# Kernel tuning notes

Measured on AMD Instinct MI355X. Metric: run time of the kernel, lower is better.

## Reference

```python
import jax, jax.numpy as jnp
from jax import lax


D_MODEL = 1024
BATCH = 8
SEQ = 2048
DEPTH = 2

N_MEM = 256
RWKV_HEADS = 8
RWKV_HEAD_DIM = 64
RWKV_W = RWKV_HEADS * RWKV_HEAD_DIM
W_LORA = 64
A_LORA = 64
G_LORA = 128
RWKV_IN = 3 * RWKV_W + W_LORA + A_LORA + G_LORA
RWKV_LN_EPS = RWKV_HEAD_DIM * 1e-5
LRU_BLOCKS = 8
LRU_W = 512
LRU_BLOCK_DIM = LRU_W // LRU_BLOCKS
CONV_WIDTH = 4
LRU_C = 8.0
MLA_HEADS = 8
MLA_NOPE = 64
MLA_ROPE = 32
MLA_QK = MLA_NOPE + MLA_ROPE
MLA_V = 64
Q_RANK = 256
KV_RANK = 128
ROPE_THETA = 10000.0
Q_BLOCK = 128
N_BRANCH = 3
BRANCH_W = 512
XA_HEADS = 4
XA_HEAD_DIM = 128
XA_W = XA_HEADS * XA_HEAD_DIM
D_FF = -(-8 * D_MODEL // (3 * 256)) * 256
LRU_OFF = RWKV_IN
MLA_OFF = LRU_OFF + 2 * LRU_W
GATE_OFF = MLA_OFF + Q_RANK + KV_RANK + MLA_ROPE
D_IN = GATE_OFF + N_BRANCH * D_MODEL


def rms_norm(x, g, eps=1e-6):
    xf = x.astype(jnp.float32)
    y = xf * lax.rsqrt(jnp.mean(xf * xf, axis=-1, keepdims=True) + eps)
    return (y * g.astype(jnp.float32)).astype(x.dtype)


def rope(x, cos, sin):
    x1, x2 = jnp.split(x, 2, axis=-1)
    return jnp.concatenate([x1 * cos - x2 * sin, x2 * cos + x1 * sin], axis=-1)


def token_shift(p):
    return jnp.pad(p, ((0, 0), (1, 0), (0, 0)))[:, :-1]


def rwkv7_scan(r, w, k, v, kk, kka):
    B, S, H, N = r.shape

    def step(state, inp):
        r_t, w_t, k_t, v_t, kk_t, kka_t = inp
        sa = jnp.einsum('bhvk,bhk->bhv', state, kk_t)
        state = (state * w_t[:, :, None, :] - sa[..., None] * kka_t[:, :, None, :]
                 + v_t[..., None] * k_t[:, :, None, :])
        return state, jnp.einsum('bhvk,bhk->bhv', state, r_t)

    xs = tuple(jnp.swapaxes(t, 0, 1) for t in (r, w, k, v, kk, kka))
    s0 = jnp.zeros((B, H, N, N), jnp.float32)
    _, ys = lax.scan(step, s0, xs)
    return jnp.swapaxes(ys, 0, 1)


def rwkv7_mix(p, mu, w0, w_up, a0, a_up, g_up, k_k, k_a, r_k, ln_g, ln_b):
    B, S, _ = p.shape
    p = p + (token_shift(p) - p) * mu
    o1, o2, o3 = RWKV_W, 2 * RWKV_W, 3 * RWKV_W
    r, k, v, wd, ad, gd = jnp.split(p, [o1, o2, o3, o3 + W_LORA, o3 + W_LORA + A_LORA], axis=-1)
    w_raw = -jax.nn.softplus(-(w0 + jnp.tanh(wd) @ w_up).astype(jnp.float32)) - 0.5
    decay = jnp.exp(-jnp.exp(w_raw))
    a = jax.nn.sigmoid(a0 + ad @ a_up)
    g = jax.nn.sigmoid(gd) @ g_up
    heads = lambda t: t.reshape(B, S, RWKV_HEADS, RWKV_HEAD_DIM)
    kk = heads(k * k_k).astype(jnp.float32)
    kk = kk / jnp.maximum(jnp.sqrt(jnp.sum(kk * kk, axis=-1, keepdims=True)), 1e-12)
    k = k * (1.0 + (a - 1.0) * k_a)
    r, k, v, decay, a = heads(r), heads(k), heads(v), heads(decay), heads(a)
    y = rwkv7_scan(r, decay, k, v, kk, kk * a)
    mean = jnp.mean(y, axis=-1, keepdims=True)
    var = jnp.mean(jnp.square(y - mean), axis=-1, keepdims=True)
    y = ((y - mean) * lax.rsqrt(var + RWKV_LN_EPS)).reshape(B, S, RWKV_W) * ln_g + ln_b
    bonus = jnp.sum(r * k * r_k, axis=-1, keepdims=True) * v
    y = y + bonus.reshape(B, S, RWKV_W)
    return (y * g).astype(p.dtype)


def _lin_combine(e1, e2):
    a1, b1 = e1
    a2, b2 = e2
    return a1 * a2, a2 * b1 + b2


def rglru_mix(xb, gb, conv_w, conv_b, wa, ba, wx, bx, lam):
    B, S, _ = xb.shape
    xc = lax.conv_general_dilated(xb, conv_w[:, None, :].astype(xb.dtype), window_strides=(1,),
                                  padding=[(CONV_WIDTH - 1, 0)],
                                  dimension_numbers=('NWC', 'WIO', 'NWC'),
                                  feature_group_count=LRU_W) + conv_b
    xh = xc.reshape(B, S, LRU_BLOCKS, LRU_BLOCK_DIM)
    r = jax.nn.sigmoid(jnp.einsum('bsni,nij->bsnj', xh, wa).reshape(B, S, LRU_W) + ba)
    i = jax.nn.sigmoid(jnp.einsum('bsni,nij->bsnj', xh, wx).reshape(B, S, LRU_W) + bx)
    log_a = -LRU_C * r.astype(jnp.float32) * jax.nn.softplus(-lam.astype(jnp.float32))
    a = jnp.exp(log_a)
    u = jnp.sqrt(-jnp.expm1(2.0 * log_a)) * (i * xc)
    _, h = lax.associative_scan(_lin_combine, (a, u), axis=1)
    return (h * jax.nn.gelu(gb)).astype(xb.dtype)


def causal_attention(q, k, v):
    B, S, H, Dk = q.shape
    nb = S // Q_BLOCK
    scale = Dk ** -0.5
    qb = q.reshape(B, nb, Q_BLOCK, H, Dk).transpose(1, 0, 2, 3, 4)
    kpos = jnp.arange(S)

    def block(args):
        qi, bi = args
        qpos = bi * Q_BLOCK + jnp.arange(Q_BLOCK)
        s = jnp.einsum('bqhd,bkhd->bhqk', qi, k, preferred_element_type=jnp.float32) * scale
        s = jnp.where(kpos[None, :] <= qpos[:, None], s, -jnp.inf)
        pr = jax.nn.softmax(s, axis=-1)
        return jnp.einsum('bhqk,bkhd->bqhd', pr.astype(v.dtype), v)

    o = lax.map(block, (qb, jnp.arange(nb)))
    return o.transpose(1, 0, 2, 3, 4).reshape(B, S, H, v.shape[-1])


def mla_mix(cq, ckv, kr, cos, sin, q_norm, w_uq, kv_norm, w_ukv, q_gain, k_gain):
    B, S, _ = cq.shape
    q = (rms_norm(cq, q_norm) @ w_uq).reshape(B, S, MLA_HEADS, MLA_QK)
    kv = (rms_norm(ckv, kv_norm) @ w_ukv).reshape(B, S, MLA_HEADS, MLA_NOPE + MLA_V)
    k_nope, v = jnp.split(kv, [MLA_NOPE], axis=-1)
    k = jnp.concatenate([k_nope, jnp.broadcast_to(kr[:, :, None, :], (B, S, MLA_HEADS, MLA_ROPE))], axis=-1)
    q = rms_norm(q, q_gain)
    k = rms_norm(k, k_gain)
    q = jnp.concatenate([q[..., :MLA_NOPE], rope(q[..., MLA_NOPE:], cos, sin).astype(q.dtype)], axis=-1)
    k = jnp.concatenate([k[..., :MLA_NOPE], rope(k[..., MLA_NOPE:], cos, sin).astype(k.dtype)], axis=-1)
    return causal_attention(q, k, v).reshape(B, S, MLA_HEADS * MLA_V)


def memory_xattn(h, m, w_q, w_kv, q_gain, k_gain, w_o):
    B, S, _ = h.shape
    M = m.shape[1]
    q = rms_norm((h @ w_q).reshape(B, S, XA_HEADS, XA_HEAD_DIM), q_gain)
    kv = (m @ w_kv).reshape(B, M, XA_HEADS, 2 * XA_HEAD_DIM)
    k, v = jnp.split(kv, 2, axis=-1)
    k = rms_norm(k, k_gain)
    s = jnp.einsum('bqhd,bkhd->bhqk', q, k, preferred_element_type=jnp.float32) * XA_HEAD_DIM ** -0.5
    pr = jax.nn.softmax(s, axis=-1)
    o = jnp.einsum('bhqk,bkhd->bqhd', pr.astype(v.dtype), v).reshape(B, S, XA_W)
    return o @ w_o


def swiglu(h, w1, w3, w2):
    return (jax.nn.silu(h @ w1) * (h @ w3)) @ w2


def setup_inputs(seed: int = 0) -> dict:
    key = jax.random.key(seed)
    ks = iter(jax.random.split(key, 64))

    def nrm(shape, scale):
        return jax.random.normal(next(ks), shape, jnp.float32) * scale

    def gain(shape):
        return 1.0 + nrm(shape, 0.1)

    L, D = DEPTH, D_MODEL
    x = nrm((BATCH, SEQ, D), 1.0)
    mem = nrm((BATCH, N_MEM, D), 1.0)
    positions = (jnp.arange(SEQ, dtype=jnp.int32)[None, :]
                 + jax.random.randint(next(ks), (BATCH, 1), 0, 4096, dtype=jnp.int32))
    a_c = jax.random.uniform(next(ks), (L, LRU_W), jnp.float32, 0.9, 0.999)
    a_base = a_c ** (1.0 / LRU_C)
    lru_lambda = jnp.log(a_base) - jnp.log1p(-a_base)
    return {
        'x': x,
        'mem': mem,
        'positions': positions,
        'norm_mix': gain((L, D)),
        'norm_xattn': gain((L, D)),
        'norm_mem': gain((L, D)),
        'norm_ffn': gain((L, D)),
        'w_in': nrm((L, D, D_IN), D ** -0.5),
        'b_gate': nrm((L, N_BRANCH * D), 0.1),
        'rwkv_mu': jax.random.uniform(next(ks), (L, RWKV_IN), jnp.float32),
        'rwkv_w0': nrm((L, RWKV_W), 0.5) - 0.5,
        'rwkv_w_up': nrm((L, W_LORA, RWKV_W), 0.1),
        'rwkv_a0': nrm((L, RWKV_W), 0.5),
        'rwkv_a_up': nrm((L, A_LORA, RWKV_W), A_LORA ** -0.5),
        'rwkv_g_up': nrm((L, G_LORA, RWKV_W), G_LORA ** -0.5),
        'rwkv_k_k': gain((L, RWKV_W)),
        'rwkv_k_a': gain((L, RWKV_W)),
        'rwkv_r_k': nrm((L, RWKV_HEADS, RWKV_HEAD_DIM), 0.1),
        'rwkv_ln_g': gain((L, RWKV_W)),
        'rwkv_ln_b': nrm((L, RWKV_W), 0.01),
        'lru_conv_w': nrm((L, CONV_WIDTH, LRU_W), CONV_WIDTH ** -0.5),
        'lru_conv_b': nrm((L, LRU_W), 0.01),
        'lru_wa': nrm((L, LRU_BLOCKS, LRU_BLOCK_DIM, LRU_BLOCK_DIM), LRU_BLOCK_DIM ** -0.5),
        'lru_ba': nrm((L, LRU_W), 0.01),
        'lru_wx': nrm((L, LRU_BLOCKS, LRU_BLOCK_DIM, LRU_BLOCK_DIM), LRU_BLOCK_DIM ** -0.5),
        'lru_bx': nrm((L, LRU_W), 0.01),
        'lru_lambda': lru_lambda,
        'mla_q_norm': gain((L, Q_RANK)),
        'mla_w_uq': nrm((L, Q_RANK, MLA_HEADS * MLA_QK), Q_RANK ** -0.5),
        'mla_kv_norm': gain((L, KV_RANK)),
        'mla_w_ukv': nrm((L, KV_RANK, MLA_HEADS * (MLA_NOPE + MLA_V)), KV_RANK ** -0.5),
        'mla_q_gain': gain((L, MLA_QK)),
        'mla_k_gain': gain((L, MLA_QK)),
        'w_branch': nrm((L, N_BRANCH, BRANCH_W, D), BRANCH_W ** -0.5),
        'w_out': nrm((L, D, D), D ** -0.5),
        'xa_w_q': nrm((L, D, XA_W), D ** -0.5),
        'xa_w_kv': nrm((L, D, 2 * XA_W), D ** -0.5),
        'xa_q_gain': gain((L, XA_HEAD_DIM)),
        'xa_k_gain': gain((L, XA_HEAD_DIM)),
        'xa_w_o': nrm((L, XA_W, D), XA_W ** -0.5),
        'ffn_w1': nrm((L, D, D_FF), D ** -0.5),
        'ffn_w3': nrm((L, D, D_FF), D ** -0.5),
        'ffn_w2': nrm((L, D_FF, D), D_FF ** -0.5),
    }


def reference(x, mem, positions, norm_mix, norm_xattn, norm_mem, norm_ffn, w_in, b_gate,
              rwkv_mu, rwkv_w0, rwkv_w_up, rwkv_a0, rwkv_a_up, rwkv_g_up, rwkv_k_k, rwkv_k_a,
              rwkv_r_k, rwkv_ln_g, rwkv_ln_b, lru_conv_w, lru_conv_b, lru_wa, lru_ba, lru_wx,
              lru_bx, lru_lambda, mla_q_norm, mla_w_uq, mla_kv_norm, mla_w_ukv, mla_q_gain,
              mla_k_gain, w_branch, w_out, xa_w_q, xa_w_kv, xa_q_gain, xa_k_gain, xa_w_o,
              ffn_w1, ffn_w3, ffn_w2):
    B, S, _ = x.shape
    inv_freq = ROPE_THETA ** (-jnp.arange(0, MLA_ROPE, 2, dtype=jnp.float32) / MLA_ROPE)
    ang = positions.astype(jnp.float32)[..., None] * inv_freq
    cos = jnp.cos(ang)[:, :, None, :]
    sin = jnp.sin(ang)[:, :, None, :]
    for l in range(DEPTH):
        h = rms_norm(x, norm_mix[l])
        p = h @ w_in[l]
        y_a = rwkv7_mix(p[..., :RWKV_IN], rwkv_mu[l], rwkv_w0[l], rwkv_w_up[l], rwkv_a0[l],
                        rwkv_a_up[l], rwkv_g_up[l], rwkv_k_k[l], rwkv_k_a[l], rwkv_r_k[l],
# ... rest of the reference not shown
```

## Files before the change

### kernel.hip

```cpp
#include <hip/hip_runtime.h>
#include <cstdio>
#include <cstdint>

#define LAS __attribute__((address_space(3)))
#define GAS __attribute__((address_space(1)))
typedef unsigned short bf16;
typedef short bf16x8 __attribute__((ext_vector_type(8)));
typedef float f32x4 __attribute__((ext_vector_type(4)));
typedef float f32x2 __attribute__((ext_vector_type(2)));
typedef unsigned u32x4 __attribute__((ext_vector_type(4)));
typedef unsigned u32x2 __attribute__((ext_vector_type(2)));

__device__ __forceinline__ unsigned f2bf(float f) { unsigned u = __builtin_bit_cast(unsigned, f); return (u + 0x7fffu + ((u >> 16) & 1u)) >> 16; }
typedef __bf16 bf16x2_t __attribute__((ext_vector_type(2)));
__device__ __forceinline__ unsigned pk2(float lo, float hi) { const f32x2 v = {lo, hi}; const bf16x2_t b = __builtin_convertvector(v, bf16x2_t); return __builtin_bit_cast(unsigned, b); }
__device__ __forceinline__ float bf2f(bf16 b) { return __builtin_bit_cast(float, (unsigned)b << 16); }
__device__ __forceinline__ float bflo(unsigned u) { return __builtin_bit_cast(float, u << 16); }
__device__ __forceinline__ float bfhi(unsigned u) { return __builtin_bit_cast(float, u & 0xffff0000u); }
__device__ __forceinline__ u32x4 pk8(f32x4 a, f32x4 b) { u32x4 w; w.x = pk2(a.x, a.y); w.y = pk2(a.z, a.w); w.z = pk2(b.x, b.y); w.w = pk2(b.z, b.w); return w; }
__device__ __forceinline__ float sigmoidf_(float x) { return 1.f / (1.f + __expf(-x)); }
__device__ __forceinline__ float fsig(float x) { return __builtin_amdgcn_rcpf(1.f + __builtin_amdgcn_exp2f(-1.4426950408889634f * x)); }
__device__ __forceinline__ int mk_tid(int wid_s) { int t = wid_s * 64 + (int)__builtin_amdgcn_mbcnt_hi(~0u, __builtin_amdgcn_mbcnt_lo(~0u, 0u)); asm volatile("" : "+v"(t)); return t; }
#define LBAR() asm volatile("s_waitcnt lgkmcnt(0)\n\ts_barrier" ::: "memory")
__device__ __forceinline__ float wave_sum(float v) {
// ... 421 lines not shown
        float psum = 0.f;
#pragma unroll
        for (int k4 = 0; k4 < 4; ++k4)
#pragma unroll
            for (int r = 0; r < 4; ++r) { const float pv = __builtin_amdgcn_exp2f(sT[k4][r] - mnew); sT[k4][r] = pv; psum += pv; }
        lsum = lsum * alpha + psum;
#pragma unroll
        for (int d = 0; d < NDT; ++d) oT[d] *= alpha;
#pragma unroll
        for (int kc = 0; kc < 2; ++kc) {
            const bf16x8 pb = __builtin_bit_cast(bf16x8, pk8(sT[2 * kc], sT[2 * kc + 1]));
#pragma unroll
            for (int d = 0; d < NDT; ++d) { const unsigned char* vp = Vs + (16 * d + j) * VS + (32 * kc + 4 * g) * 2;
                const u32x2 lo = *(const u32x2*)vp, hi = *(const u32x2*)(vp + 32); u32x4 w; w.x = lo.x; w.y = lo.y; w.z = hi.x; w.w = hi.y;
                oT[d] = __builtin_amdgcn_mfma_f32_16x16x32_bf16(__builtin_bit_cast(bf16x8, w), pb, oT[d], 0, 0, 0); }
        }
    }
#undef ATT_PREFETCH
    lsum += __shfl_xor(lsum, 16); lsum += __shfl_xor(lsum, 32);
    const float inv = 1.f / lsum;
#pragma unroll
    for (int d = 0; d < NDT; ++d) { u32x2 w; w.x = pk2(oT[d][0] * inv, oT[d][1] * inv); w.y = pk2(oT[d][2] * inv, oT[d][3] * inv);
        *(GAS u32x2*)(Ob + (size_t)qrow * ldo + 16 * d + 4 * g) = w; }
}

__device__ __forceinline__ void lora_act_rows(int wid_s, KP p_, int l, int r) {
    KP p = p_; asm volatile("" : "+s"(p));
    unsigned char* ws = p->ws;
    const int tid_ = mk_tid(wid_s);
    const int tid = tid_;
    const bf16* P = (const bf16*)(ws + R_P); bf16* Awa = (bf16*)(ws + WS_Y) + (size_t)r * TH * 1536 + 1024; bf16* Ag = (bf16*)(ws + WS_AG);
    const float* mu = p->in[I_MU] + l * 1792 + 1536;
    const int sub = tid & 31, j0 = sub * 8;
    f32x4 m0 = *(const f32x4*)(mu + j0), m1 = *(const f32x4*)(mu + j0 + 4);
    for (int row = blockIdx.x * 16 + (tid >> 5); row < TH; row += gridDim.x * 16) {
        const u32x4 cw = *(const u32x4*)(P + (size_t)row * NP + 1536 + j0);
        u32x4 pw = {0u, 0u, 0u, 0u}; if ((row & 2047) != 0) pw = *(const u32x4*)(P + (size_t)(row - 1) * NP + 1536 + j0);
        float c[8] = {bflo(cw.x), bfhi(cw.x), bflo(cw.y), bfhi(cw.y), bflo(cw.z), bfhi(cw.z), bflo(cw.w), bfhi(cw.w)};
        const float q[8] = {bflo(pw.x), bfhi(pw.x), bflo(pw.y), bfhi(pw.y), bflo(pw.z), bfhi(pw.z), bflo(pw.w), bfhi(pw.w)};
        const float mm[8] = {m0.x, m0.y, m0.z, m0.w, m1.x, m1.y, m1.z, m1.w};
#pragma unroll
        for (int e = 0; e < 8; ++e) { float v = c[e] + (q[e] - c[e]) * mm[e];
            if (j0 < 64) v = 2.f * fsig(2.f * v) - 1.f;
            else if (j0 >= 128) v = fsig(v);
            c[e] = v; }
        u32x4 o; o.x = pk2(c[0], c[1]); o.y = pk2(c[2], c[3]); o.z = pk2(c[4], c[5]); o.w = pk2(c[6], c[7]);
        if (j0 < 128) *(u32x4*)(Awa + (size_t)row * 1536 + j0) = o; else *(u32x4*)(Ag + (size_t)row * 128 + (j0 - 128)) = o;
    }
}
__device__ __forceinline__ void si_build_tile(int wid_s, KP p_, int l, int r, int tile) {
    KP p = p_; asm volatile("" : "+s"(p));
    unsigned char* ws = p->ws;
    const int tid_ = mk_tid(wid_s);
    const int tid = tid_, lane = tid & 63, wv = tid >> 6;
    const GAS bf16* P = (const GAS bf16*)(ws + R_P); GAS bf16* SI = (GAS bf16*)(ws + R_SI); const GAS bf16* LW = (const GAS bf16*)(ws + WS_Y) + (size_t)r * TH * 1536;
    const float* mu = p->in[I_MU] + l * 1792;
    const int row0 = tile * 32;
    const int c = tid, h = wv;
    const float w0c = p->in[I_W0][l * 512 + c], a0c = p->in[I_A0][l * 512 + c], kkc = p->in[I_KK][l * 512 + c], kac = p->in[I_KA][l * 512 + c];
    const float mur = mu[c], muk = mu[512 + c], muv = mu[1024 + c];
#pragma unroll 4
    for (int t = 0; t < 32; ++t) {
        const int row = row0 + t; const bool first = (row & 2047) == 0;
        const GAS bf16* pr = P + (size_t)row * NP; const GAS bf16* pp = pr - NP;
        const float rc = bf2f(pr[c]), kc = bf2f(pr[512 + c]), vc = bf2f(pr[1024 + c]);
        const float rp = first ? 0.f : bf2f(pp[c]), kp = first ? 0.f : bf2f(pp[512 + c]), vp = first ? 0.f : bf2f(pp[1024 + c]);
        const float wl = bf2f(LW[(size_t)row * 1536 + c]), al = bf2f(LW[(size_t)row * 1536 + 512 + c]);
        const float rr = rc + (rp - rc) * mur, k = kc + (kp - kc) * muk, v = vc + (vp - vc) * muv;
        const float om = 1.f - __expf(-0.6065306597126334f * fsig(w0c + wl));
        const float a = fsig(a0c + al);
        const float kkr = k * kkc; const float ss = wave_sum(kkr * kkr); const float kk = kkr / fmaxf(sqrtf(ss), 1e-12f);
        const float k2 = k * (1.f + (a - 1.f) * kac);
        GAS bf16* o = SI + ((size_t)((row >> 11) * 8 + h) * 2048 + (row & 2047)) * 384 + lane;
        o[0] = (bf16)f2bf(rr); o[64] = (bf16)f2bf(om); o[128] = (bf16)f2bf(k2); o[192] = (bf16)f2bf(kk); o[256] = (bf16)f2bf(kk * a); o[320] = (bf16)f2bf(v);
    }
}

template <int CTRL> __device__ __forceinline__ float dppf(float x) { return __builtin_bit_cast(float, __builtin_amdgcn_update_dpp(0, __builtin_bit_cast(int, x), CTRL, 0xF, 0xF, true)); }
__device__ __forceinline__ float allreduce16(float x) { x += dppf<0xB1>(x); x += dppf<0x4E>(x); x += dppf<0x141>(x); x += dppf<0x140>(x); return x; }
template <int MODE>
__device__ __forceinline__ void rwkv_scan_unit(int wid_s, const bf16* SIbh_, bf16* Yb_, int ystride, int quarter, float* ldsf) {
    const int tid_ = mk_tid(wid_s);
    const GAS bf16* SIbh = (const GAS bf16*)SIbh_; GAS bf16* Yb = (GAS bf16*)Yb_;
    const int tid = tid_, lane = tid & 63, wv = tid >> 6;
    float* PYb = ldsf + 2 * (16 * 384);
    u32x4 pre[4][2];
#pragma unroll
    for (int d = 0; d < 4; ++d) { pre[d][0] = *(const GAS u32x4*)(SIbh + (size_t)d * (16 * 384) + (size_t)tid * 8);
        pre[d][1] = (u32x4){0u, 0u, 0u, 0u}; if (tid < 256) pre[d][1] = *(const GAS u32x4*)(SIbh + (size_t)d * (16 * 384) + (size_t)(tid + 512) * 8); }
    f32x2 Sa = {0.f, 0.f}, Sb = {0.f, 0.f};
    const int rowl = quarter * 16 + (wv & 3) * 4 + (lane >> 4), c4 = (lane & 15) * 4;
    LBAR();
    for (int ch0 = 0; ch0 < 132; ch0 += 4) {
#pragma unroll
      for (int jj = 0; jj < 4; ++jj) {
        const int ch = ch0 + jj;
        if (ch > 128) break;
        float* B = ldsf + (ch & 1) * (16 * 384);
        if (ch < 128) {
            { float* d = B + tid * 8; const u32x4 w = pre[jj][0];
              *(f32x4*)d = (f32x4){bflo(w.x), bfhi(w.x), bflo(w.y), bfhi(w.y)}; *(f32x4*)(d + 4) = (f32x4){bflo(w.z), bfhi(w.z), bflo(w.w), bfhi(w.w)}; }
            if (tid < 256) { float* d = B + (tid + 512) * 8; const u32x4 w = pre[jj][1];
              *(f32x4*)d = (f32x4){bflo(w.x), bfhi(w.x), bflo(w.y), bfhi(w.y)}; *(f32x4*)(d + 4) = (f32x4){bflo(w.z), bfhi(w.z), bflo(w.w), bfhi(w.w)}; }
            if (ch + 4 < 128) { pre[jj][0] = *(const GAS u32x4*)(SIbh + (size_t)(ch + 4) * (16 * 384) + (size_t)tid * 8);
                if (tid < 256) pre[jj][1] = *(const GAS u32x4*)(SIbh + (size_t)(ch + 4) * (16 * 384) + (size_t)(tid + 512) * 8); }
        }
        LBAR();
        if (wv < 4) {
            if (ch < 128) {
                float* PY = PYb + (ch & 1) * (16 * 256) + wv * 64 + lane;
                const float* q = B;
                f32x4 r4 = *(const f32x4*)(q + c4), om4 = *(const f32x4*)(q + 64 + c4), k4 = *(const f32x4*)(q + 128 + c4), kk4 = *(const f32x4*)(q + 192 + c4), ka4 = *(const f32x4*)(q + 256 + c4);
                float v = q[320 + rowl];
#pragma unroll
                for (int s = 0; s < 16; ++s) {
                    const float* qn = B + ((MODE & 2) ? 0 : ((s + 1) & 15)) * 384;
                    const f32x4 nr4 = *(const f32x4*)(qn + c4), nom4 = *(const f32x4*)(qn + 64 + c4), nk4 = *(const f32x4*)(qn + 128 + c4), nkk4 = *(const f32x4*)(qn + 192 + c4), nka4 = *(const f32x4*)(qn + 256 + c4);
                    const float nv = qn[320 + rowl];
                    const f32x2 pa = Sa * (f32x2){kk4.x, kk4.y} + Sb * (f32x2){kk4.z, kk4.w};
                    const float sa = (MODE & 1) ? (pa.x + pa.y) : allreduce16(pa.x + pa.y);
                    Sa = Sa - Sa * (f32x2){om4.x, om4.y} + (f32x2){k4.x, k4.y} * v; Sb = Sb - Sb * (f32x2){om4.z, om4.w} + (f32x2){k4.z, k4.w} * v;
                    Sa = Sa - (f32x2){ka4.x, ka4.y} * sa; Sb = Sb - (f32x2){ka4.z, ka4.w} * sa;
                    const f32x2 py = Sa * (f32x2){r4.x, r4.y} + Sb * (f32x2){r4.z, r4.w};
                    PY[s * 256] = py.x + py.y;
                    r4 = nr4; om4 = nom4; k4 = nk4; kk4 = nkk4; ka4 = nka4; v = nv;
                }
            }
        } else if (ch > 0) {
            const int hw = wv - 4, s = lane >> 2, rr = lane & 3;
            const float* src = PYb + ((ch - 1) & 1) * (16 * 256) + s * 256 + hw * 64 + rr * 16;
            const f32x4 a = *(const f32x4*)src, b = *(const f32x4*)(src + 4), c = *(const f32x4*)(src + 8), d = *(const f32x4*)(src + 12);
            const float y = ((a.x + a.y) + (a.z + a.w)) + ((b.x + b.y) + (b.z + b.w)) + ((c.x + c.y) + (c.z + c.w)) + ((d.x + d.y) + (d.z + d.w));
            Yb[(size_t)((ch - 1) * 16 + s) * ystride + quarter * 16 + hw * 4 + rr] = (bf16)f2bf(y);
        }
      }
    }
    LBAR();
}

__device__ __forceinline__ void rwkv_post_tile(int wid_s, KP p_, int l, int r, int tile, int dummy) {
    KP p = p_; asm volatile("" : "+s"(p));
    unsigned char* ws = p->ws;
    const int tid_ = mk_tid(wid_s);
    const int tid = tid_, lane = tid & 63, wv = tid >> 6;
    const GAS bf16* P = (const GAS bf16*)(ws + R_P); const GAS bf16* SI = (const GAS bf16*)(ws + R_SI); GAS bf16* Y = (GAS bf16*)(ws + WS_Y) + (size_t)r * TH * 1536;
    const int row0 = tile * 32;
    const int c = tid, h = wv;
    const float rkc = p->in[I_RK][l * 512 + c], lng = p->in[I_LNG][l * 512 + c], lnb = p->in[I_LNB][l * 512 + c];
#pragma unroll 4
    for (int t = 0; t < 32; ++t) {
        const int row = row0 + t;
        const GAS bf16* si = SI + ((size_t)((row >> 11) * 8 + h) * 2048 + (row & 2047)) * 384 + lane;
        const float rr = bf2f(si[0]), k2 = bf2f(si[128]), v = bf2f(si[320]);
        const float gg = bf2f(P[(size_t)row * NP + c]);
        GAS bf16* yp = Y + (size_t)row * 1536 + c;
        const float y = bf2f(*yp);
        const float mean = wave_sum(y) * (1.f / 64.f); const float d = y - mean; const float var = wave_sum(d * d) * (1.f / 64.f);
        const float yn = d * rsqrtf(var + 64e-5f) * lng + lnb;
        const float bonus = wave_sum(rr * k2 * rkc) * v;
        if (dummy) yp = (GAS bf16*)(ws + R_P) + (size_t)row * NP + 600 + c;
        *yp = (bf16)f2bf((yn + bonus) * gg);
    }
}

__device__ __forceinline__ float gelu_tanh(float x) { const float u = 0.7978845608028654f * (x + 0.044715f * x * x * x); return x * fsig(2.f * u); }
__device__ __forceinline__ void lru_unit(int wid_s, KP p_, int l, int r, int bl, int n, float* ldsf) {
    KP p = p_; asm volatile("" : "+s"(p));
    unsigned char* ws = p->ws;
    const int tid_ = mk_tid(wid_s);
    const int tid = tid_, lane = tid & 63, wv = tid >> 6, g = lane >> 4, j = lane & 15;
    const GAS bf16* P = (const GAS bf16*)(ws + R_P) + (size_t)bl * 2048 * NP; GAS bf16* Yb = (GAS bf16*)(ws + WS_Y) + ((size_t)(r * 4 + bl) * 2048) * 1536 + 512;
    const int cg_ = n * 64 + lane;
    float* s_xc = ldsf;
    float* s_a = ldsf + 8192;
    float* s_u = ldsf + 16384;
    float* s_AH = ldsf + 24576;
    unsigned char* s_xb16 = (unsigned char*)ldsf + 102400;
    unsigned char* s_wt16 = (unsigned char*)ldsf + 120832;
    LBAR();
    for (int e = tid; e < 8192; e += 512) { const int jj = e >> 6, ii = e & 63;
        const float w = (jj < 64) ? p->in[I_WA][((size_t)l * 8 + n) * 4096 + ii * 64 + jj] : p->in[I_WX][((size_t)l * 8 + n) * 4096 + ii * 64 + (jj - 64)];
        *(bf16*)(s_wt16 + (jj * 72 + ii) * 2) = (bf16)f2bf(w); }
    const float cw0 = p->in[I_CW][(l * 4 + 0) * 512 + cg_], cw1 = p->in[I_CW][(l * 4 + 1) * 512 + cg_], cw2 = p->in[I_CW][(l * 4 + 2) * 512 + cg_], cw3 = p->in[I_CW][(l * 4 + 3) * 512 + cg_];
    const float cb = p->in[I_CB][l * 512 + cg_];
    float ba4[4], bx4[4], sp4[4];
#pragma unroll
    for (int n4 = 0; n4 < 4; ++n4) { const int c = n * 64 + 16 * n4 + j; ba4[n4] = p->in[I_BA][l * 512 + c]; bx4[n4] = p->in[I_BX][l * 512 + c];
        sp4[n4] = -8.f * 1.4426950408889634f * log1pf(__expf(-p->in[I_LAM][l * 512 + c])); }
    float hcar = 0.f;
    for (int tile = 0; tile < 16; ++tile) {
        const int t0 = tile * 128 + wv * 16;
        float xc[16]; unsigned short gbr[16];
        {
            float x3 = (t0 >= 3) ? bf2f(P[(size_t)(t0 - 3) * NP + 1792 + cg_]) : 0.f, x2 = (t0 >= 2) ? bf2f(P[(size_t)(t0 - 2) * NP + 1792 + cg_]) : 0.f, x1 = (t0 >= 1) ? bf2f(P[(size_t)(t0 - 1) * NP + 1792 + cg_]) : 0.f;
#pragma unroll
            for (int i = 0; i < 16; ++i) { const float x0 = bf2f(P[(size_t)(t0 + i) * NP + 1792 + cg_]);
                xc[i] = cw0 * x3 + cw1 * x2 + cw2 * x1 + cw3 * x0 + cb; x3 = x2; x2 = x1; x1 = x0; }
#pragma unroll
            for (int i = 0; i < 16; ++i) gbr[i] = P[(size_t)(t0 + i) * NP + 2304 + cg_];
        }
        LBAR();
#pragma unroll
        for (int i = 0; i < 16; ++i) { s_xc[(wv * 16 + i) * 64 + lane] = xc[i]; *(bf16*)(s_xb16 + ((wv * 16 + i) * 72 + lane) * 2) = (bf16)f2bf(xc[i]); }
        LBAR();
        {
            f32x4 acc[8];
            const bf16x8 a0 = *(const bf16x8*)(s_xb16 + ((16 * wv + j) * 72 + 8 * g) * 2), a1 = *(const bf16x8*)(s_xb16 + ((16 * wv + j) * 72 + 32 + 8 * g) * 2);
#pragma unroll
            for (int nn = 0; nn < 8; ++nn) { acc[nn] = (f32x4){0.f, 0.f, 0.f, 0.f};
                const bf16x8 b0 = *(const bf16x8*)(s_wt16 + ((16 * nn + j) * 72 + 8 * g) * 2), b1 = *(const bf16x8*)(s_wt16 + ((16 * nn + j) * 72 + 32 + 8 * g) * 2);
                acc[nn] = __builtin_amdgcn_mfma_f32_16x16x32_bf16(a0, b0, acc[nn], 0, 0, 0); acc[nn] = __builtin_amdgcn_mfma_f32_16x16x32_bf16(a1, b1, acc[nn], 0, 0, 0); }
#pragma unroll
            for (int n4 = 0; n4 < 4; ++n4)
#pragma unroll
                for (int rr = 0; rr < 4; ++rr) { const int tk = 16 * wv + 4 * g + rr, c = 16 * n4 + j;
                    const float rg = fsig(acc[n4][rr] + ba4[n4]), ig = fsig(acc[n4 + 4][rr] + bx4[n4]);
                    const float a = __builtin_amdgcn_exp2f(sp4[n4] * rg);
                    const float uu = __builtin_amdgcn_sqrtf(fmaxf(1.f - a * a, 0.f)) * (ig * s_xc[tk * 64 + c]);
                    s_a[tk * 64 + c] = a; s_u[tk * 64 + c] = uu; }
        }
// ... 56 lines not shown
        float ss = 0.f;
#pragma unroll
        for (int e = 0; e < 8; ++e) ss += nv[e] * nv[e];
        ss += __shfl_xor(ss, 1); ss += __shfl_xor(ss, 2); ss += __shfl_xor(ss, 4); ss += __shfl_xor(ss, 8);
        const float rs = rsqrtf(ss * (1.f / 128.f) + 1e-6f);
#pragma unroll
        for (int e = 0; e < 8; ++e) nv[e] *= rs * kg[8 * sub + e];
        u32x4 o; o.x = pk2(nv[0], nv[1]); o.y = pk2(nv[2], nv[3]); o.z = pk2(nv[4], nv[5]); o.w = pk2(nv[6], nv[7]);
        *(u32x4*)kp = o;
    }
}
__device__ __forceinline__ void memb_rows(int wid_s, KP p_) {
    KP p = p_; asm volatile("" : "+s"(p));
    unsigned char* ws = p->ws;
    const int tid_ = mk_tid(wid_s);
    const int tid = tid_, lane = tid & 63, wv = tid >> 6;
    const float* mem = p->in[I_MEM]; bf16* memb = (bf16*)(ws + R_MEMB);
    for (int row = blockIdx.x * 8 + wv; row < 2048; row += gridDim.x * 8) {
        const f32x4* xr = (const f32x4*)(mem + (size_t)row * 1024) + lane; f32x4 v[4]; float s = 0.f;
#pragma unroll
        for (int jq = 0; jq < 4; ++jq) { v[jq] = xr[64 * jq]; s += (v[jq].x * v[jq].x + v[jq].y * v[jq].y) + (v[jq].z * v[jq].z + v[jq].w * v[jq].w); }
        const float rs = rsqrtf(wave_sum(s) * (1.f / 1024.f) + 1e-6f);
#pragma unroll
        for (int jq = 0; jq < 4; ++jq) { u32x2 w; w.x = pk2(v[jq].x * rs, v[jq].y * rs); w.y = pk2(v[jq].z * rs, v[jq].w * rs); *((u32x2*)(memb + (size_t)row * 1024) + lane + 64 * jq) = w; }
    }
}

#define XB_TMO      128
#define XB_XCNT(j)  (256  + 64 * (j))
#define XB_XSUB(j)  (1280 + 64 * (j))
#define XB_XGEN(j)  (2304 + 64 * (j))
#define XB_TOP      3328
#define XB_TOPGEN   3392
#define XCD_BAR_WORDS 3456
#define XB_SPIN_CAP (1u << 22)
__device__ __forceinline__ unsigned xb_ld(unsigned* p)              { return __hip_atomic_load(p, __ATOMIC_RELAXED, __HIP_MEMORY_SCOPE_AGENT); }
__device__ __forceinline__ unsigned xb_add(unsigned* p, unsigned v) { return __hip_atomic_fetch_add(p, v, __ATOMIC_RELAXED, __HIP_MEMORY_SCOPE_AGENT); }
__device__ __forceinline__ unsigned xb_xcc_id() { return (unsigned)__builtin_amdgcn_s_getreg((3 << 11) | 20) & 0xFu; }
#define XB_SPIN(cond, bar) do { unsigned _sp = 0; while (cond) { __builtin_amdgcn_s_sleep(1); \
    if ((++_sp & 255u) == 0u) { if (xb_ld(&(bar)[XB_TMO])) break; if (_sp > XB_SPIN_CAP) { atomicAdd(&(bar)[XB_TMO], 1u); break; } } } } while (0)
__device__ __forceinline__ void xcd_barrier_complete(unsigned* bar, unsigned x, unsigned& nloc, unsigned& nx) {
    const unsigned G = gridDim.x;
    unsigned sum, cnt, mine, sp = 0u;
    for (;;) {
        sum = 0u; cnt = 0u; mine = 0u;
#pragma unroll
        for (unsigned j = 0; j < 16; ++j) { const unsigned c = xb_ld(&bar[XB_XCNT(j)]); sum += c; cnt += (c > 0u) ? 1u : 0u; mine = (j == x) ? c : mine; }
        if (sum == G) break;
        __builtin_amdgcn_s_sleep(1);
        if ((++sp & 255u) == 0u) { if (xb_ld(&bar[XB_TMO])) break; if (sp > XB_SPIN_CAP) { atomicAdd(&bar[XB_TMO], 1u); break; } }
    }
    nloc = mine > 0u ? mine : 1u; nx = cnt > 0u ? cnt : 1u;
}
__device__ __forceinline__ void grid_barrier1(int wid_s, unsigned* bar, volatile unsigned* st) {
    asm volatile("s_waitcnt vmcnt(0)" ::: "memory");
    __syncthreads();
    if (mk_tid(wid_s) == 0) {
        const unsigned x = xb_xcc_id();
        __builtin_amdgcn_s_waitcnt(0);
        unsigned nloc = st[0], nx = st[1];
        if (nloc == 0u) { xcd_barrier_complete(bar, x, nloc, nx); st[0] = nloc; st[1] = nx; }
        const unsigned old = xb_add(&bar[XB_XSUB(x)], 1u);
        const unsigned gen = old / nloc;
        if (old + 1u == (gen + 1u) * nloc) {
            __builtin_amdgcn_fence(__ATOMIC_RELEASE, "agent");
            asm volatile("s_waitcnt vmcnt(0)" ::: "memory");
            const unsigned og = xb_add(&bar[XB_TOP], 1u);
            const unsigned tg = og / nx;
            if (og + 1u == (tg + 1u) * nx) xb_add(&bar[XB_TOPGEN], 1u);
            else XB_SPIN(xb_ld(&bar[XB_TOPGEN]) == tg, bar);
            __builtin_amdgcn_fence(__ATOMIC_ACQUIRE, "agent");
            xb_add(&bar[XB_XGEN(x)], 1u);
            asm volatile("s_waitcnt vmcnt(0)" ::: "memory");
        } else {
            XB_SPIN(xb_ld(&bar[XB_XGEN(x)]) == gen, bar);
            __builtin_amdgcn_fence(__ATOMIC_ACQUIRE, "agent");
            asm volatile("s_waitcnt vmcnt(0)" ::: "memory");
        }
    }
    __syncthreads();
}
__device__ __forceinline__ void grid_barrier(int wid_s, unsigned* bar, volatile unsigned* st) { int nb = 1 + RB(8); asm volatile("" : "+s"(nb)); for (int q = 0; q < nb; ++q) grid_barrier1(wid_s, bar, st); }
template <class Epi>
__device__ __forceinline__ void run_gemm(int wid_s, LAS unsigned char* lds, const bf16* A, int lda, const bf16* Bt, int M, int N, int K, const Epi& E) {
    int bx_ = blockIdx.x, gx_ = gridDim.x; asm volatile("" : "+s"(bx_), "+s"(gx_), "+s"(K), "+s"(lda));
    pg8::Gemm g{A, Bt, M, N, K, lda}; pg8::StaticOrder S; S.init(M, N, gx_, bx_);
    if (ON(1)) pg8::gemm_phase<Epi, pg8::StaticOrder>(wid_s, lds, g, S, E);
}

__device__ __forceinline__ unsigned char* wsl_(KP p) { unsigned char* w = p->ws; asm volatile("" : "+s"(w)); return w; }
__global__ void __launch_bounds__(512, 2) fwd_kernel(Params parg) {
    KP p = (KP)__builtin_amdgcn_kernarg_segment_ptr();
    extern __shared__ __attribute__((aligned(16))) unsigned char lds_raw[];
    const int wid_s = __builtin_amdgcn_readfirstlane((int)threadIdx.x >> 6);
    LAS unsigned char* lds3 = (LAS unsigned char*)lds_raw;
    unsigned char* lds = lds_raw; float* ldsf = (float*)lds_raw;
    unsigned char* ws = p->ws;
    const int bid = blockIdx.x;
    unsigned* ctl = (unsigned*)(wsl_(p) + WS_CTL);
    bf16* xb = (bf16*)(wsl_(p) + WS_XB); float* part = (float*)(wsl_(p) + WS_PART); float* pq = (float*)(wsl_(p) + WS_PQ); float* pkv = (float*)(wsl_(p) + WS_PKV);
    bf16* Y = (bf16*)(wsl_(p) + WS_Y);
    float* xcur = p->out;
    volatile unsigned* bst = (volatile unsigned*)(lds + QIDX_OFF + 16);
    if (threadIdx.x == 0) { bst[0] = 0u; bst[1] = 0u; (void)xb_add(&ctl[1024 + XB_XCNT(xb_xcc_id())], 1u); }
    __syncthreads();

    for (int l_ = 0; l_ < 2; ++l_) {
        int l = l_; asm volatile("" : "+s"(l));
        { REPLOOP(0) { if (ON(0)) phase_convert(wid_s, p, l, ldsf);
        grid_barrier(wid_s, ctl + 1024, bst); } }
        for (int r_ = 0; r_ < 2; ++r_) {
            int r = r_; asm volatile("" : "+s"(r));
            { REPLOOP(1) { EpiP E{(bf16*)(wsl_(p) + R_P), part + (size_t)r * TH * 16, pq, pkv};
              run_gemm(wid_s, lds3, xb + (size_t)r * TH * 1024, 1024, (const bf16*)(wsl_(p) + W_IN), TH, NP, 1024, E);
            grid_barrier(wid_s, ctl + 1024, bst); } }
            { REPLOOP(2) {
            if (ON(2)) lora_act_rows(wid_s, p, l, r);
            { EpiQ E{(bf16*)(wsl_(p) + R_Q), pq}; run_gemm(wid_s, lds3, (const bf16*)(wsl_(p) + R_P) + 2816, NP, (const bf16*)(wsl_(p) + W_MQ), TH, 768, 256, E); }
            { EpiKV E{(bf16*)(wsl_(p) + R_KM), (bf16*)(wsl_(p) + R_VT), pkv}; run_gemm(wid_s, lds3, (const bf16*)(wsl_(p) + R_P) + 3072, NP, (const bf16*)(wsl_(p) + W_MKV), TH, 1024, 128, E); }
            grid_barrier(wid_s, ctl + 1024, bst); } }
            { REPLOOP(9) { EpiBf E{Y + (size_t)r * TH * 1536, 1536}; run_gemm(wid_s, lds3, Y + (size_t)r * TH * 1536 + 1024, 1536, (const bf16*)(wsl_(p) + W_BWA), TH, 1024, 128, E);
            grid_barrier(wid_s, ctl + 1024, bst); } }
            { REPLOOP(13) { if (ON(2)) for (int tile = bid; tile < TH / 32; tile += gridDim.x) si_build_tile(wid_s, p, l, r, tile); } }
            if (ON(7)) kfix_rows(wid_s, p, l, r);
            grid_barrier(wid_s, ctl + 1024, bst);
            { REPLOOP(3) {
            if (ON(3) && !(q && RB(10)) && bid < 128) { const int xcd = bid & 7, idx = bid >> 3, hh = xcd * 4 + (idx >> 2), quarter = idx & 3;
                if (q == 0 || SCANMODE == 0) rwkv_scan_unit<0>(wid_s, (const bf16*)(wsl_(p) + R_SI) + (size_t)hh * 2048 * 384, Y + ((size_t)(r * 4 + (hh >> 3)) * 2048) * 1536 + (hh & 7) * 64, 1536, quarter, ldsf);
                else rwkv_scan_unit<SCANMODE>(wid_s, (const bf16*)(wsl_(p) + R_SI) + (size_t)hh * 2048 * 384, (bf16*)(wsl_(p) + R_P) + ((size_t)(hh >> 3) * 2048) * NP + 600 + (hh & 7) * 64, NP, quarter, ldsf); }
            else if (ON(4) && !(q && RB(11)) && bid >= 128 && bid < 160) { const int uu = bid - 128; lru_unit(wid_s, p, l, r, uu >> 3, uu & 7, ldsf); }
            {
                unsigned* ctr = ctl + q * 4 + l * 2 + r; volatile int* qidx = (volatile int*)(lds + QIDX_OFF);
                for (;;) {
                    __syncthreads();
                    if (mk_tid(wid_s) == 0) *qidx = (int)atomicAdd(ctr, 1u);
                    __syncthreads();
                    const int u = *qidx;
                    if (u >= 512 || !ON(5) || (q && RB(12))) break;
                    const int qb = 15 - (u >> 5), bh = u & 31, bl = bh >> 3, h = bh & 7;
                    attn_unit<96, 64, true, true>(wid_s, lds, (const bf16*)(wsl_(p) + R_Q) + (size_t)bl * 2048 * 768 + h * 96, 768, (const bf16*)(wsl_(p) + R_KM) + (size_t)bl * 2048 * 768 + h * 96, 768,
                        (const bf16*)(wsl_(p) + R_VT) + (size_t)(bl * 8 + h) * 64 * 2048, 2048, Y + ((size_t)(r * 4 + bl) * 2048) * 1536 + 1024 + h * 64, 1536,
                        qb * 128, 2 * qb + 2, p->in[I_QG] + l * 96, (const int*)p->in[I_POS] + (r * 4 + bl) * 2048, 0.14724444527f  );
                }
            }
            grid_barrier(wid_s, ctl + 1024, bst); } }
            { REPLOOP(14) { EpiBf E{(bf16*)(wsl_(p) + R_P), NP}; run_gemm(wid_s, lds3, (const bf16*)(wsl_(p) + WS_AG), 128, (const bf16*)(wsl_(p) + W_GUP), TH, 512, 128, E);
            grid_barrier(wid_s, ctl + 1024, bst); } }
            { REPLOOP(16) { if (ON(6)) for (int tile = bid; tile < TH / 32; tile += gridDim.x) rwkv_post_tile(wid_s, p, l, r, tile, q); } }
            grid_barrier(wid_s, ctl + 1024, bst);
        }
        if (ON(7)) memb_rows(wid_s, p);
        { REPLOOP(4) {
        for (int n = 0; n < 3; ++n) {
            { EpiGate E{(bf16*)(wsl_(p) + R_GS), part, p->in[I_BGATE] + l * 3072 + n * 1024}; run_gemm(wid_s, lds3, xb, 1024, (const bf16*)(wsl_(p) + W_GATE) + (size_t)n * 1024 * 1024, T, 1024, 1024, E); }
            { EpiProj E{(const bf16*)(wsl_(p) + R_GS), (float*)(wsl_(p) + R_MS), (bf16*)(wsl_(p) + R_MG), n}; run_gemm(wid_s, lds3, Y + n * 512, 1536, (const bf16*)(wsl_(p) + W_BR) + (size_t)n * 1024 * 512, T, 1024, 512, E); }
        }
        grid_barrier(wid_s, ctl + 1024, bst); } }
        { int nw = 1 + RB(15); asm volatile("" : "+s"(nw)); for (int q = 0; q < nw; ++q) { EpiRes E{l == 0 ? p->in[I_X] : xcur, xcur, xb, part, q + 1 < nw}; run_gemm(wid_s, lds3, (const bf16*)(wsl_(p) + R_MG), 1024, (const bf16*)(wsl_(p) + W_OUT), T, 1024, 1024, E); if (q + 1 < nw) grid_barrier(wid_s, ctl + 1024, bst); } }
        { REPLOOP(19) { EpiMemKV E{(bf16*)(wsl_(p) + R_MK), (bf16*)(wsl_(p) + R_MVT)}; run_gemm(wid_s, lds3, (const bf16*)(wsl_(p) + R_MEMB), 1024, (const bf16*)(wsl_(p) + W_XKV), 2048, 1024, 1024, E); } }
        grid_barrier(wid_s, ctl + 1024, bst);
        if (ON(7)) mkfix_rows(wid_s, p, l);
        { REPLOOP(5) { EpiXQ E{(bf16*)(wsl_(p) + R_XQ), part}; run_gemm(wid_s, lds3, xb, 1024, (const bf16*)(wsl_(p) + W_XQ), T, 512, 1024, E);
        grid_barrier(wid_s, ctl + 1024, bst); } }
        { REPLOOP(6) {
        if (ON(8)) for (int u = bid; u < 512; u += gridDim.x) { const int qb = u & 15, bh = u >> 4, b = bh >> 2, h = bh & 3;
            attn_unit<128, 128, false, false>(wid_s, lds, (const bf16*)(wsl_(p) + R_XQ) + (size_t)b * 2048 * 512 + h * 128, 512, (const bf16*)(wsl_(p) + R_MK) + (size_t)b * 256 * 512 + h * 128, 512,
                (const bf16*)(wsl_(p) + R_MVT) + (size_t)(b * 4 + h) * 128 * 256, 256, (bf16*)(wsl_(p) + R_XO) + (size_t)b * 2048 * 512 + h * 128, 512,
                qb * 128, 4, p->in[I_XQG] + l * 128, nullptr, 0.12751743082f  ); }
        grid_barrier(wid_s, ctl + 1024, bst); } }
        { int nw = 1 + RB(17); asm volatile("" : "+s"(nw)); for (int q = 0; q < nw; ++q) { EpiRes E{xcur, xcur, xb, part, q + 1 < nw}; run_gemm(wid_s, lds3, (const bf16*)(wsl_(p) + R_XO), 512, (const bf16*)(wsl_(p) + W_XO), T, 1024, 512, E); if (q + 1 < nw) grid_barrier(wid_s, ctl + 1024, bst); } }
        grid_barrier(wid_s, ctl + 1024, bst);
        { REPLOOP(7) { EpiFFN1 E{(bf16*)(wsl_(p) + R_H), part}; run_gemm(wid_s, lds3, xb, 1024, (const bf16*)(wsl_(p) + W_13), T, 5632, 1024, E);
        grid_barrier(wid_s, ctl + 1024, bst); } }
        { int nw = 1 + RB(18); asm volatile("" : "+s"(nw)); for (int q = 0; q < nw; ++q) { EpiRes E{xcur, xcur, xb, part, q + 1 < nw}; run_gemm(wid_s, lds3, (const bf16*)(wsl_(p) + R_H), DFF, (const bf16*)(wsl_(p) + W_2), T, 1024, DFF, E); if (q + 1 < nw) grid_barrier(wid_s, ctl + 1024, bst); } }
        grid_barrier(wid_s, ctl + 1024, bst);
    }
}

extern "C" void kernel_launch(void* const* d_in, const int* in_sizes, int n_in, void* d_out, int out_size, void* d_ws, size_t ws_size, hipStream_t stream) {
    static int grid = 0;
    if (grid == 0) {
        int dev = 0, cus = 0, per_cu = 0;
        if (n_in != 43 || ws_size < WS_END) { fprintf(stderr, "kernel_launch: unexpected n_in %d / ws %zu\n", n_in, ws_size); grid = -1; return; }
        (void)hipGetDevice(&dev);
        (void)hipDeviceGetAttribute(&cus, hipDeviceAttributeMultiprocessorCount, dev);
        (void)hipFuncSetAttribute((const void*)fwd_kernel, hipFuncAttributeMaxDynamicSharedMemorySize, LDS_BYTES);
        (void)hipOccupancyMaxActiveBlocksPerMultiprocessor(&per_cu, (const void*)fwd_kernel, 512, LDS_BYTES);
        fprintf(stderr, "cus %d per_cu %d ws %zu\n", cus, per_cu, ws_size);
        grid = cus * (per_cu >= 1 ? 1 : 0);
        if (grid <= 0) { grid = -1; return; }
    }
    if (grid < 0) return;
    Params p{};
    for (int i = 0; i < 43; ++i) p.in[i] = (const float*)d_in[i];
    p.out = (float*)d_out; p.ws = (unsigned char*)d_ws;
    (void)hipMemsetAsync((char*)d_ws + WS_CTL, 0, 32768, stream);
    void* args[] = {&p};
    hipError_t e = hipLaunchCooperativeKernel((const void*)fwd_kernel, dim3(grid), dim3(512), args, LDS_BYTES, stream);
    if (e != hipSuccess) fprintf(stderr, "cooperative launch failed: %s (grid %d)\n", hipGetErrorString(e), grid);
}
```

Before: 3.138 ms.

## Specialize scan helper waves for loading and overlap g-up GEMM with scan phase

Reworks the RWKV scan so three helper waves each prefetch whole chunks into registers and convert them into a four-deep LDS ring, taking turns by chunk. A single wave now does the output reduction, and the compute waves no longer stall on conversion work. The g_up GEMM moves into the scan/attention phase on blocks that are otherwise idle, with its tile order rotated, which removes one grid barrier. The trade-off is more LDS per block and more register pressure in the helper waves. The GEMM may also compete with the attention work queue.

```diff
diff --git a/kernel.hip b/kernel.hip
--- a/kernel.hip
+++ b/kernel.hip
@@ -527,32 +527,26 @@
 __device__ __forceinline__ void rwkv_scan_unit(int wid_s, const bf16* SIbh_, bf16* Yb_, int ystride, int quarter, float* ldsf) {
     const int tid_ = mk_tid(wid_s);
     const GAS bf16* SIbh = (const GAS bf16*)SIbh_; GAS bf16* Yb = (GAS bf16*)Yb_;
-    const int tid = tid_, lane = tid & 63, wv = tid >> 6;
-    float* PYb = ldsf + 2 * (16 * 384);
-    u32x4 pre[4][2];
-#pragma unroll
-    for (int d = 0; d < 4; ++d) { pre[d][0] = *(const GAS u32x4*)(SIbh + (size_t)d * (16 * 384) + (size_t)tid * 8);
-        pre[d][1] = (u32x4){0u, 0u, 0u, 0u}; if (tid < 256) pre[d][1] = *(const GAS u32x4*)(SIbh + (size_t)d * (16 * 384) + (size_t)(tid + 512) * 8); }
+    const int tid = tid_, lane = tid & 63, wv = tid >> 6, hw = wv - 4;
+    float* PYb = ldsf + 4 * (16 * 384);
+    u32x4 hreg[12];
+    if (wv >= 4 && wv < 7) {
+#pragma unroll
+        for (int i = 0; i < 12; ++i) hreg[i] = *(const GAS u32x4*)(SIbh + (size_t)hw * (16 * 384) + (size_t)(lane + 64 * i) * 8);
+    }
     f32x2 Sa = {0.f, 0.f}, Sb = {0.f, 0.f};
     const int rowl = quarter * 16 + (wv & 3) * 4 + (lane >> 4), c4 = (lane & 15) * 4;
-    LBAR();
-    for (int ch0 = 0; ch0 < 132; ch0 += 4) {
-#pragma unroll
-      for (int jj = 0; jj < 4; ++jj) {
-        const int ch = ch0 + jj;
-        if (ch > 128) break;
-        float* B = ldsf + (ch & 1) * (16 * 384);
-        if (ch < 128) {
-            { float* d = B + tid * 8; const u32x4 w = pre[jj][0];
-              *(f32x4*)d = (f32x4){bflo(w.x), bfhi(w.x), bflo(w.y), bfhi(w.y)}; *(f32x4*)(d + 4) = (f32x4){bflo(w.z), bfhi(w.z), bflo(w.w), bfhi(w.w)}; }
-            if (tid < 256) { float* d = B + (tid + 512) * 8; const u32x4 w = pre[jj][1];
-              *(f32x4*)d = (f32x4){bflo(w.x), bfhi(w.x), bflo(w.y), bfhi(w.y)}; *(f32x4*)(d + 4) = (f32x4){bflo(w.z), bfhi(w.z), bflo(w.w), bfhi(w.w)}; }
-            if (ch + 4 < 128) { pre[jj][0] = *(const GAS u32x4*)(SIbh + (size_t)(ch + 4) * (16 * 384) + (size_t)tid * 8);
-                if (tid < 256) pre[jj][1] = *(const GAS u32x4*)(SIbh + (size_t)(ch + 4) * (16 * 384) + (size_t)(tid + 512) * 8); }
-        }
+    __syncthreads();
+#define SCAN_CONVERT(cn) do { float* Bd = ldsf + ((cn) & 3) * (16 * 384); \
+        _Pragma("unroll") for (int i = 0; i < 12; ++i) { float* d = Bd + (lane + 64 * i) * 8; const u32x4 w = hreg[i]; \
+            *(f32x4*)d = (f32x4){bflo(w.x), bfhi(w.x), bflo(w.y), bfhi(w.y)}; *(f32x4*)(d + 4) = (f32x4){bflo(w.z), bfhi(w.z), bflo(w.w), bfhi(w.w)}; } \
+        if ((cn) + 3 < 128) { _Pragma("unroll") for (int i = 0; i < 12; ++i) hreg[i] = *(const GAS u32x4*)(SIbh + (size_t)((cn) + 3) * (16 * 384) + (size_t)(lane + 64 * i) * 8); } } while (0)
+    if (wv == 4) SCAN_CONVERT(0);
+    for (int ch = 0; ch <= 128; ++ch) {
         LBAR();
         if (wv < 4) {
             if (ch < 128) {
+                const float* B = ldsf + (ch & 3) * (16 * 384);
                 float* PY = PYb + (ch & 1) * (16 * 256) + wv * 64 + lane;
                 const float* q = B;
                 f32x4 r4 = *(const f32x4*)(q + c4), om4 = *(const f32x4*)(q + 64 + c4), k4 = *(const f32x4*)(q + 128 + c4), kk4 = *(const f32x4*)(q + 192 + c4), ka4 = *(const f32x4*)(q + 256 + c4);
@@ -571,16 +565,24 @@
                     r4 = nr4; om4 = nom4; k4 = nk4; kk4 = nkk4; ka4 = nka4; v = nv;
                 }
             }
-        } else if (ch > 0) {
-            const int hw = wv - 4, s = lane >> 2, rr = lane & 3;
-            const float* src = PYb + ((ch - 1) & 1) * (16 * 256) + s * 256 + hw * 64 + rr * 16;
-            const f32x4 a = *(const f32x4*)src, b = *(const f32x4*)(src + 4), c = *(const f32x4*)(src + 8), d = *(const f32x4*)(src + 12);
-            const float y = ((a.x + a.y) + (a.z + a.w)) + ((b.x + b.y) + (b.z + b.w)) + ((c.x + c.y) + (c.z + c.w)) + ((d.x + d.y) + (d.z + d.w));
-            Yb[(size_t)((ch - 1) * 16 + s) * ystride + quarter * 16 + hw * 4 + rr] = (bf16)f2bf(y);
-        }
-      }
-    }
-    LBAR();
+        } else if (wv == 7) {
+            if (ch > 0) {
+                const int s = lane >> 2, rr = lane & 3;
+#pragma unroll
+                for (int mw = 0; mw < 4; ++mw) {
+                    const float* src = PYb + ((ch - 1) & 1) * (16 * 256) + s * 256 + mw * 64 + rr * 16;
+                    const f32x4 a = *(const f32x4*)src, b = *(const f32x4*)(src + 4), c = *(const f32x4*)(src + 8), d = *(const f32x4*)(src + 12);
+                    const float y = ((a.x + a.y) + (a.z + a.w)) + ((b.x + b.y) + (b.z + b.w)) + ((c.x + c.y) + (c.z + c.w)) + ((d.x + d.y) + (d.z + d.w));
+                    Yb[(size_t)((ch - 1) * 16 + s) * ystride + quarter * 16 + mw * 4 + rr] = (bf16)f2bf(y);
+                }
+            }
+        } else {
+            const int cn = ch + 1;
+            if (cn < 128 && (cn % 3) == hw) SCAN_CONVERT(cn);
+        }
+    }
+#undef SCAN_CONVERT
+    __syncthreads();
 }
 
 __device__ __forceinline__ void rwkv_post_tile(int wid_s, KP p_, int l, int r, int tile, int dummy) {
@@ -803,9 +805,9 @@
 }
 __device__ __forceinline__ void grid_barrier(int wid_s, unsigned* bar, volatile unsigned* st) { int nb = 1 + RB(8); asm volatile("" : "+s"(nb)); for (int q = 0; q < nb; ++q) grid_barrier1(wid_s, bar, st); }
 template <class Epi>
-__device__ __forceinline__ void run_gemm(int wid_s, LAS unsigned char* lds, const bf16* A, int lda, const bf16* Bt, int M, int N, int K, const Epi& E) {
+__device__ __forceinline__ void run_gemm(int wid_s, LAS unsigned char* lds, const bf16* A, int lda, const bf16* Bt, int M, int N, int K, const Epi& E, int shift = 0) {
     int bx_ = blockIdx.x, gx_ = gridDim.x; asm volatile("" : "+s"(bx_), "+s"(gx_), "+s"(K), "+s"(lda));
-    pg8::Gemm g{A, Bt, M, N, K, lda}; pg8::StaticOrder S; S.init(M, N, gx_, bx_);
+    pg8::Gemm g{A, Bt, M, N, K, lda}; pg8::StaticOrder S; S.init(M, N, gx_, (bx_ + shift) % gx_);
     if (ON(1)) pg8::gemm_phase<Epi, pg8::StaticOrder>(wid_s, lds, g, S, E);
 }
 
@@ -850,6 +852,7 @@
                 if (q == 0 || SCANMODE == 0) rwkv_scan_unit<0>(wid_s, (const bf16*)(wsl_(p) + R_SI) + (size_t)hh * 2048 * 384, Y + ((size_t)(r * 4 + (hh >> 3)) * 2048) * 1536 + (hh & 7) * 64, 1536, quarter, ldsf);
                 else rwkv_scan_unit<SCANMODE>(wid_s, (const bf16*)(wsl_(p) + R_SI) + (size_t)hh * 2048 * 384, (bf16*)(wsl_(p) + R_P) + ((size_t)(hh >> 3) * 2048) * NP + 600 + (hh & 7) * 64, NP, quarter, ldsf); }
             else if (ON(4) && !(q && RB(11)) && bid >= 128 && bid < 160) { const int uu = bid - 128; lru_unit(wid_s, p, l, r, uu >> 3, uu & 7, ldsf); }
+            else if (q == 0) { EpiBf E{(bf16*)(wsl_(p) + R_P), NP}; run_gemm(wid_s, lds3, (const bf16*)(wsl_(p) + WS_AG), 128, (const bf16*)(wsl_(p) + W_GUP), TH, 512, 128, E, 96); }
             {
                 unsigned* ctr = ctl + q * 4 + l * 2 + r; volatile int* qidx = (volatile int*)(lds + QIDX_OFF);
                 for (;;) {
@@ -864,8 +867,6 @@
                         qb * 128, 2 * qb + 2, p->in[I_QG] + l * 96, (const int*)p->in[I_POS] + (r * 4 + bl) * 2048, 0.14724444527f  );
                 }
             }
-            grid_barrier(wid_s, ctl + 1024, bst); } }
-            { REPLOOP(14) { EpiBf E{(bf16*)(wsl_(p) + R_P), NP}; run_gemm(wid_s, lds3, (const bf16*)(wsl_(p) + WS_AG), 128, (const bf16*)(wsl_(p) + W_GUP), TH, 512, 128, E);
             grid_barrier(wid_s, ctl + 1024, bst); } }
             { REPLOOP(16) { if (ON(6)) for (int tile = bid; tile < TH / 32; tile += gridDim.x) rwkv_post_tile(wid_s, p, l, r, tile, q); } }
             grid_barrier(wid_s, ctl + 1024, bst);
```

Result: faster. 3.075 ms (-2.0%).
